# Kernel tuning notes

Measured on AMD Instinct MI355X. Metric: run time of the kernel, lower is better.

## Reference

```python
"""Hybrid parallel-branch decoder block (Griffin-style gated merge) with two causal token mixers.

Inputs:
  x          (BATCH, SEQ, D_MODEL)  residual stream
  norm_g     (DEPTH, D_MODEL)       pre-RMSNorm gains
  w_in       (DEPTH, D_MODEL, IN_WIDTH) single combined input projection
  qnorm_a/knorm_a, qnorm_b/knorm_b (DEPTH, HEAD_DIM) QK-norm gains
  sinks_a    (DEPTH, A_Q_HEADS)     learned attention-sink logits of mixer A
  rel_bias   (N_BUCKETS, A_Q_HEADS + B_HEADS) T5 relative-position bias, shared by all layers
  w_proj_a   (DEPTH, A_WIDTH, D_MODEL), w_proj_b (DEPTH, B_WIDTH, D_MODEL) branch projections
  w_out      (DEPTH, D_MODEL, D_MODEL) output projection
Output: (BATCH, SEQ, D_MODEL)

Per layer: h = RMSNorm(x); one projection h @ w_in is split into
  mixer A: sliding-window (128) GQA with per-head sinks, banded 128-blocks, + SiLU gate path
  mixer B: DSA-style indexer top-k sparse attention (gathered keys), + SiLU gate path
  per-channel sigmoid merge gates (one per branch)
  y = x + W_out( g_A * P_A(attnA * silu(zA)) + g_B * P_B(attnB * silu(zB)) )
"""
import math
import jax, jax.numpy as jnp
from jax import lax
import numpy as np

D_MODEL = 1024
BATCH = 8
SEQ = 2048
DEPTH = 1

HEAD_DIM = 64
A_Q_HEADS = 8
A_KV_HEADS = 2
A_GROUPS = A_Q_HEADS // A_KV_HEADS
A_WIDTH = A_Q_HEADS * HEAD_DIM
B_HEADS = 8
B_WIDTH = B_HEADS * HEAD_DIM
IDX_HEADS = 8
IDX_DIM = 32
WINDOW = 128
BLOCK = 128
TOPK_MAX = 256
N_BUCKETS = 32
MAX_DISTANCE = 128
RMS_EPS = 1e-6
SPLIT_SIZES = (
    A_WIDTH,
    A_KV_HEADS * HEAD_DIM,
    A_KV_HEADS * HEAD_DIM,
    A_WIDTH,
    B_WIDTH,
    B_WIDTH,
    B_WIDTH,
    B_WIDTH,
    IDX_HEADS * IDX_DIM,
    IDX_DIM,
    IDX_HEADS,
    2 * D_MODEL,
)
IN_WIDTH = sum(SPLIT_SIZES)


def rms_norm(x, g):
    xf = x.astype(jnp.float32)
    xf = xf * lax.rsqrt(jnp.mean(xf * xf, axis=-1, keepdims=True) + RMS_EPS)
    return (xf * g.astype(jnp.float32)).astype(x.dtype)


def t5_bucket(n):
    """Causal T5 bucket of distance n = t - s (>= 0): 16 exact, 16 log-spaced up to MAX_DISTANCE."""
    n = jnp.maximum(n, 0)
    max_exact = N_BUCKETS // 2
    nf = jnp.maximum(n, 1).astype(jnp.float32)
    large = max_exact + (jnp.log(nf / max_exact) / math.log(MAX_DISTANCE / max_exact)
                         * (N_BUCKETS - max_exact)).astype(jnp.int32)
    large = jnp.minimum(large, N_BUCKETS - 1)
    return jnp.where(n < max_exact, n, large)


def swa_sink_attention(q, k, v, sinks, table_a):
    """q (B,S,HQ,D); k,v (B,S,HKV,D); sinks (HQ,); table_a (N_BUCKETS,HQ) -> (B,S,HQ*D)."""
    B, S = q.shape[0], q.shape[1]
    nb = S // BLOCK
    qb = q.reshape(B, nb, BLOCK, A_KV_HEADS, A_GROUPS, HEAD_DIM)

    def band(t):
        tp = jnp.pad(t, ((0, 0), (BLOCK, 0), (0, 0), (0, 0)))
        prev = tp[:, :S].reshape(B, nb, BLOCK, A_KV_HEADS, HEAD_DIM)
        cur = t.reshape(B, nb, BLOCK, A_KV_HEADS, HEAD_DIM)
        return jnp.concatenate([prev, cur], axis=2)

    kb, vb = band(k), band(v)
    scores = jnp.einsum('bnqhgd,bnkhd->bnhgqk', qb, kb,
                        preferred_element_type=jnp.float32) * (HEAD_DIM ** -0.5)
    t_loc = jnp.arange(BLOCK)[:, None]
    s_loc = jnp.arange(2 * BLOCK)[None, :]
    dist = t_loc + BLOCK - s_loc
    bias = table_a.astype(jnp.float32)[t5_bucket(dist)]
    bias = bias.transpose(2, 0, 1).reshape(A_KV_HEADS, A_GROUPS, BLOCK, 2 * BLOCK)
    blk = jnp.arange(nb)[:, None, None]
    valid = (dist >= 0) & (dist < WINDOW) & (blk * BLOCK - BLOCK + s_loc >= 0)
    scores = jnp.where(valid[None, :, None, None], scores + bias, -jnp.inf)
    sink = jnp.broadcast_to(
        sinks.astype(jnp.float32).reshape(A_KV_HEADS, A_GROUPS)[None, None, :, :, None, None],
        scores.shape[:-1] + (1,))
    probs = jax.nn.softmax(jnp.concatenate([scores, sink], axis=-1), axis=-1)[..., :-1]
    out = jnp.einsum('bnhgqk,bnkhd->bnqhgd', probs.astype(v.dtype), vb)
    return out.reshape(B, S, A_Q_HEADS * HEAD_DIM)


def dsa_attention(q, k, v, q_idx, k_idx, w_idx, table_b):
    """q,k,v (B,S,H,D); q_idx (B,S,HI,DI); k_idx (B,S,DI); w_idx (B,S,HI) -> (B,S,H*D)."""
    B, S = q.shape[0], q.shape[1]
    nb = S // BLOCK
    top_k = min(TOPK_MAX, S // 4)
    k_flat = k.reshape(B, S, B_HEADS * HEAD_DIM)
    v_flat = v.reshape(B, S, B_HEADS * HEAD_DIM)
    key_pos = jnp.arange(S)
    gather = jax.vmap(lambda table, ix: table[ix])

    def one_block(args):
        i, qblk, qiblk, wblk = args
        t = i * BLOCK + jnp.arange(BLOCK)
        dots = jnp.einsum('bqhe,bse->bqhs', qiblk, k_idx,
                          preferred_element_type=jnp.float32) * (IDX_DIM ** -0.5)
        w = wblk.astype(jnp.float32) * (IDX_HEADS ** -0.5)
        score_idx = jnp.einsum('bqh,bqhs->bqs', w, jax.nn.relu(dots))
        causal = key_pos[None, :] <= t[:, None]
        score_idx = jnp.where(causal[None], score_idx, -jnp.inf)
        _, idx = lax.top_k(score_idx, top_k)
        valid = idx <= t[None, :, None]
        kg = gather(k_flat, idx).reshape(B, BLOCK, top_k, B_HEADS, HEAD_DIM)
        vg = gather(v_flat, idx).reshape(B, BLOCK, top_k, B_HEADS, HEAD_DIM)
        sc = jnp.einsum('bqhd,bqkhd->bhqk', qblk, kg,
                        preferred_element_type=jnp.float32) * (HEAD_DIM ** -0.5)
        bias = table_b.astype(jnp.float32)[t5_bucket(t[None, :, None] - idx)]
        sc = jnp.where(valid[:, None], sc + bias.transpose(0, 3, 1, 2), -jnp.inf)
        p = jax.nn.softmax(sc, axis=-1)
        return jnp.einsum('bhqk,bqkhd->bqhd', p.astype(v.dtype), vg)

    def to_blocks(t):
        return jnp.moveaxis(t.reshape((B, nb, BLOCK) + t.shape[2:]), 1, 0)

    outs = lax.map(one_block, (jnp.arange(nb), to_blocks(q), to_blocks(q_idx), to_blocks(w_idx)))
    return jnp.moveaxis(outs, 0, 1).reshape(B, S, B_HEADS * HEAD_DIM)


def setup_inputs(seed: int = 0) -> dict:
    key = jax.random.key(seed)
    ks = jax.random.split(key, 12)
    f32 = jnp.float32
    return {
        "x": jax.random.normal(ks[0], (BATCH, SEQ, D_MODEL), f32),
        "norm_g": 1.0 + 0.05 * jax.random.normal(ks[1], (DEPTH, D_MODEL), f32),
        "w_in": jax.random.normal(ks[2], (DEPTH, D_MODEL, IN_WIDTH), f32) * D_MODEL ** -0.5,
        "qnorm_a": 1.0 + 0.05 * jax.random.normal(ks[3], (DEPTH, HEAD_DIM), f32),
        "knorm_a": 1.0 + 0.05 * jax.random.normal(ks[4], (DEPTH, HEAD_DIM), f32),
        "sinks_a": 0.5 * jax.random.normal(ks[5], (DEPTH, A_Q_HEADS), f32),
        "qnorm_b": 1.0 + 0.05 * jax.random.normal(ks[6], (DEPTH, HEAD_DIM), f32),
        "knorm_b": 1.0 + 0.05 * jax.random.normal(ks[7], (DEPTH, HEAD_DIM), f32),
        "rel_bias": 0.5 * jax.random.normal(ks[8], (N_BUCKETS, A_Q_HEADS + B_HEADS), f32),
        "w_proj_a": jax.random.normal(ks[9], (DEPTH, A_WIDTH, D_MODEL), f32) * A_WIDTH ** -0.5,
        "w_proj_b": jax.random.normal(ks[10], (DEPTH, B_WIDTH, D_MODEL), f32) * B_WIDTH ** -0.5,
        "w_out": jax.random.normal(ks[11], (DEPTH, D_MODEL, D_MODEL), f32) * D_MODEL ** -0.5,
    }


def reference(x, norm_g, w_in, qnorm_a, knorm_a, sinks_a, qnorm_b, knorm_b, rel_bias,
              w_proj_a, w_proj_b, w_out):
    B, S = x.shape[0], x.shape[1]
    offsets = [int(o) for o in np.cumsum(SPLIT_SIZES)[:-1]]
    table_a = rel_bias[:, :A_Q_HEADS]
    table_b = rel_bias[:, A_Q_HEADS:]
    for l in range(DEPTH):
        h = rms_norm(x, norm_g[l])
        proj = jnp.einsum('bsd,de->bse', h, w_in[l])
        (qa, ka, va, za, qb, kb, vb, zb, qi, ki, wi, gates) = jnp.split(proj, offsets, axis=-1)
        qa = rms_norm(qa.reshape(B, S, A_Q_HEADS, HEAD_DIM), qnorm_a[l])
        ka = rms_norm(ka.reshape(B, S, A_KV_HEADS, HEAD_DIM), knorm_a[l])
        va = va.reshape(B, S, A_KV_HEADS, HEAD_DIM)
        ya = swa_sink_attention(qa, ka, va, sinks_a[l], table_a) * jax.nn.silu(za)
        qb = rms_norm(qb.reshape(B, S, B_HEADS, HEAD_DIM), qnorm_b[l])
        kb = rms_norm(kb.reshape(B, S, B_HEADS, HEAD_DIM), knorm_b[l])
        vb = vb.reshape(B, S, B_HEADS, HEAD_DIM)
        qi = qi.reshape(B, S, IDX_HEADS, IDX_DIM)
        yb = dsa_attention(qb, kb, vb, qi, ki, wi, table_b) * jax.nn.silu(zb)
        g = jax.nn.sigmoid(gates.astype(jnp.float32)).astype(x.dtype)
        merged = (g[..., :D_MODEL] * jnp.einsum('bse,ed->bsd', ya, w_proj_a[l])
                  + g[..., D_MODEL:] * jnp.einsum('bse,ed->bsd', yb, w_proj_b[l]))
        x = x + jnp.einsum('bsd,de->bse', merged, w_out[l])
    return x
```

## Files before the change

### kernel.hip

```cpp
#include <hip/hip_runtime.h>
#include <hip/hip_cooperative_groups.h>
#include <cstdio>
#include <cstdint>
namespace cg = cooperative_groups;

#define LAS __attribute__((address_space(3)))
typedef _Float16 h16;
typedef _Float16 h16x2 __attribute__((ext_vector_type(2)));
typedef _Float16 h16x4 __attribute__((ext_vector_type(4)));
typedef _Float16 h16x8 __attribute__((ext_vector_type(8)));
typedef float f32x2 __attribute__((ext_vector_type(2)));
typedef float f32x4 __attribute__((ext_vector_type(4)));
typedef float f32x16 __attribute__((ext_vector_type(16)));
typedef unsigned u32x2 __attribute__((ext_vector_type(2)));
typedef unsigned u32x4 __attribute__((ext_vector_type(4)));
typedef short s16x4 __attribute__((ext_vector_type(4)));

__device__ __forceinline__ unsigned pkh(float lo, float hi) { const f32x2 v = {lo, hi}; const h16x2 h = __builtin_convertvector(v, h16x2); return __builtin_bit_cast(unsigned, h); }
__device__ __forceinline__ float sigmoidf_fast(float g) { g = fminf(fmaxf(g, -30.f), 30.f); return __builtin_amdgcn_rcpf(1.0f + __builtin_amdgcn_exp2f(-1.4426950408889634f * g)); }

constexpr int NBATCH = 8, SEQ = 2048, DM = 1024, MROWS = NBATCH * SEQ, INW = 5672;
constexpr int IDXP = 304;
constexpr float RMS_EPS = 1e-6f, LOG2E = 1.4426950408889634f, QSCALE = 0.125f * 1.4426950408889634f;
constexpr float HSCALE = 16.f, WSCALE = 64.f, INV_HW = 1.0f / (16.f * 64.f);
// ... 281 lines not shown
        sum = 0u; cnt = 0u; mine = 0u;
#pragma unroll
        for (unsigned j = 0; j < 16; ++j) { const unsigned c = xb_ld(&bar[XB_XCNT(j)]); sum += c; cnt += (c > 0u) ? 1u : 0u; mine = (j == x) ? c : mine; }
        if (sum == G) break;
        __builtin_amdgcn_s_sleep(1);
        if ((++sp & 255u) == 0u) { if (xb_ld(&bar[XB_TMO])) break; if (sp > XB_SPIN_CAP) { atomicAdd(&bar[XB_TMO], 1u); break; } }
    }
    nloc = mine > 0u ? mine : 1u; nx = cnt > 0u ? cnt : 1u;
}

__device__ __forceinline__ void xcd_barrier(const XcdBarrier& b) {
    asm volatile("s_waitcnt vmcnt(0)" ::: "memory");
    __syncthreads();
    if (threadIdx.x == 0) {
        unsigned* bar = b.bar;
        __builtin_amdgcn_s_waitcnt(0);
        unsigned nloc = b.st[0], nx = b.st[1];
        if (nloc == 0u) { xcd_barrier_complete(bar, b.x, nloc, nx); b.st[0] = nloc; b.st[1] = nx; }
        const unsigned old = xb_add(&bar[XB_XSUB(b.x)], 1u);
        const unsigned gen = old / nloc;
        if (old + 1u == (gen + 1u) * nloc) {
            __builtin_amdgcn_fence(__ATOMIC_RELEASE, "agent");
            asm volatile("s_waitcnt vmcnt(0)" ::: "memory");
            const unsigned og = xb_add(&bar[XB_TOP], 1u);
            const unsigned tg = og / nx;
            if (og + 1u == (tg + 1u) * nx) xb_add(&bar[XB_TOPGEN], 1u);
            else XB_SPIN(xb_ld(&bar[XB_TOPGEN]) == tg, bar);
            __builtin_amdgcn_fence(__ATOMIC_ACQUIRE, "agent");
            xb_add(&bar[XB_XGEN(b.x)], 1u);
            asm volatile("s_waitcnt vmcnt(0)" ::: "memory");
        } else {
            XB_SPIN(xb_ld(&bar[XB_XGEN(b.x)]) == gen, bar);
            __builtin_amdgcn_fence(__ATOMIC_ACQUIRE, "agent");
            asm volatile("s_waitcnt vmcnt(0)" ::: "memory");
        }
    }
    __syncthreads();
}

struct Frame {
    LAS unsigned char* lds;
    int tid, lane, wave, vcu, G;
    unsigned char* ws;
    const float *x, *norm_g, *w_in, *qna, *kna, *sinks, *qnb, *knb, *relb, *wpa, *wpb, *wout;
    float* out;
};

__device__ __forceinline__ float wave_sum(float v) {
#pragma unroll
    for (int o = 1; o < 64; o <<= 1) v += __shfl_xor(v, o);
    return v;
}
__device__ __forceinline__ int t5_bucket(int n) {
    if (n < 16) return n < 0 ? 0 : n;
    const int l = 16 + (int)(logf((float)n * 0.0625f) / logf(8.0f) * 16.0f);
    return l > 31 ? 31 : l;
}

__device__ __forceinline__ int win_src_col(int n) { return n < 3328 ? n : (n < 5376 ? n + 296 : (n < 5672 ? n - 2048 : -1)); }
template <bool INPROJ>
__device__ __forceinline__ void p0_transpose_item(const float* W, int srcN, int k0, int n0, h16* WT, int ldk, int kdst0, LAS float* scr, int lane, float scale) {
    const int n = n0 + (lane & 31); const int col = INPROJ ? win_src_col(n) : n;
#pragma unroll 8
    for (int i = 0; i < 32; ++i) { const int kk = 2 * i + (lane >> 5); scr[kk * 33 + (lane & 31)] = (col >= 0) ? W[(size_t)(k0 + kk) * srcN + col] * scale : 0.f; }
    LDS_WAIT(); asm volatile("" ::: "memory");
    const int c = lane & 7;
#pragma unroll
    for (int j = 0; j < 4; ++j) { const int nn = (lane >> 3) + 8 * j; const LAS float* s = scr + (8 * c) * 33 + nn;
        float v[8];
#pragma unroll
        for (int e = 0; e < 8; ++e) v[e] = s[e * 33];
        u32x4 o; o.x = pkh(v[0], v[1]); o.y = pkh(v[2], v[3]); o.z = pkh(v[4], v[5]); o.w = pkh(v[6], v[7]);
        *(u32x4*)(WT + (size_t)(n0 + nn) * ldk + kdst0 + k0 + 8 * c) = o;
        if (INPROJ && n0 >= 5376) {
            float r[8];
#pragma unroll
            for (int e = 0; e < 8; ++e) r[e] = v[e] - (float)(h16)v[e];
            u32x4 q; q.x = pkh(r[0], r[1]); q.y = pkh(r[2], r[3]); q.z = pkh(r[4], r[5]); q.w = pkh(r[6], r[7]);
            *(u32x4*)(WT + (size_t)(n0 + nn + 512) * ldk + kdst0 + k0 + 8 * c) = q;
        } }
    LDS_WAIT(); asm volatile("" ::: "memory");
}
__device__ __forceinline__ void p0_norm_row(const float* xrow, const float* g, h16* orow, int lane) {
    f32x4 v[4]; float s = 0.f;
#pragma unroll
    for (int j = 0; j < 4; ++j) { v[j] = *((const f32x4*)xrow + lane + 64 * j); s += (v[j].x * v[j].x + v[j].y * v[j].y) + (v[j].z * v[j].z + v[j].w * v[j].w); }
    const float r = rsqrtf(wave_sum(s) * (1.0f / DM) + RMS_EPS);
#pragma unroll
    for (int j = 0; j < 4; ++j) { const f32x4 gg = *((const f32x4*)g + lane + 64 * j); const f32x4 hv = v[j] * r * gg * HSCALE;
        const h16 h0 = (h16)hv.x, h1 = (h16)hv.y, h2 = (h16)hv.z, h3 = (h16)hv.w;
        u32x2 hi, lo; hi.x = pkh(hv.x, hv.y); hi.y = pkh(hv.z, hv.w);
        lo.x = pkh(hv.x - (float)h0, hv.y - (float)h1); lo.y = pkh(hv.z - (float)h2, hv.w - (float)h3);
        *((u32x2*)(orow + 1024) + lane + 64 * j) = hi; *((u32x2*)orow + lane + 64 * j) = lo; }
}
__device__ __forceinline__ void p0_prologue(Frame& F) {
    LAS float* scr = (LAS float*)(F.lds + F.wave * 16384);
    const int gw = F.vcu * NWAVES + F.wave, NGW = F.G * NWAVES;
    h16* Win = (h16*)(F.ws + WS_WIN); h16* Wp = (h16*)(F.ws + WS_WP); h16* Wo = (h16*)(F.ws + WS_WO);
    constexpr int I_IN = 16 * 184, I_P = 8 * 32, I_O = 16 * 32;
    constexpr int NITEMS = I_IN + 2 * I_P + I_O;
    for (int it = gw; it < NITEMS; it += NGW) {
        int r = it;
        if (r < I_IN) { p0_transpose_item<true>(F.w_in, INW, 64 * (r / 184), 32 * (r % 184), Win, 1024, 0, scr, F.lane, WSCALE); continue; } r -= I_IN;
        if (r < I_P) { p0_transpose_item<false>(F.wpa, DM, 64 * (r / 32), 32 * (r % 32), Wp, 1024, 0, scr, F.lane, 1.f); continue; } r -= I_P;
        if (r < I_P) { p0_transpose_item<false>(F.wpb, DM, 64 * (r / 32), 32 * (r % 32), Wp, 1024, 512, scr, F.lane, 1.f); continue; } r -= I_P;
        p0_transpose_item<false>(F.wout, DM, 64 * (r / 32), 32 * (r % 32), Wo, 1024, 0, scr, F.lane, 1.f);
    }
    h16* H2 = (h16*)(F.ws + WS_H2);
    for (int m = gw; m < MROWS; m += NGW) p0_norm_row(F.x + (size_t)m * DM, F.norm_g, H2 + (size_t)m * 2048, F.lane);
}

__device__ __forceinline__ void headnorm_pass(Frame& F, h16* buf, int pitch, int ncols, const float* gain, float scale) {
    const int cpr = ncols / 8;
    const size_t total = (size_t)MROWS * cpr;
    const size_t gl = (size_t)(F.vcu * NTHREADS + F.tid), NG = (size_t)F.G * NTHREADS;
    const int c8 = (int)(gl & 7);
    float gn[8];
#pragma unroll
    for (int e = 0; e < 8; ++e) gn[e] = gain[c8 * 8 + e] * scale;
    for (size_t ci = gl; ci < total; ci += NG) {
        const size_t row = ci / cpr; const int ch = (int)(ci % cpr);
        h16* p = buf + row * pitch + ch * 8;
        const h16x8 v = *(const h16x8*)p; float f[8]; float ss = 0.f;
#pragma unroll
        for (int e = 0; e < 8; ++e) { f[e] = (float)v[e]; ss += f[e] * f[e]; }
        ss += __shfl_xor(ss, 1); ss += __shfl_xor(ss, 2); ss += __shfl_xor(ss, 4);
        const float r = rsqrtf(ss * (1.0f / 64.0f) + RMS_EPS);
        u32x4 o; o.x = pkh(f[0] * r * gn[0], f[1] * r * gn[1]); o.y = pkh(f[2] * r * gn[2], f[3] * r * gn[3]); o.z = pkh(f[4] * r * gn[4], f[5] * r * gn[5]); o.w = pkh(f[6] * r * gn[6], f[7] * r * gn[7]);
        *(u32x4*)p = o;
    }
}

constexpr size_t WS_QH = 32 * MiB, WS_QL = 40 * MiB, WS_KH = 48 * MiB, WS_KL = 49 * MiB, WS_WI = 50 * MiB;
__device__ __forceinline__ void idx_prepass(Frame& F) {
    const float* I1 = (const float*)(F.ws + WS_IDX); const float* I2 = (const float*)(F.ws + WS_IDX + IDX_BYTES); const float* I3 = (const float*)(F.ws + WS_IDX + 2 * IDX_BYTES);
    const int gw = F.vcu * NWAVES + F.wave, NGW = F.G * NWAVES, l = F.lane;
    for (int m = gw; m < MROWS; m += NGW) {
        if (l < 37) {
            const size_t o = (size_t)m * IDXP + 8 * l;
            const f32x4 a0 = *(const f32x4*)(I1 + o), a1 = *(const f32x4*)(I1 + o + 4), b0 = *(const f32x4*)(I2 + o), b1 = *(const f32x4*)(I2 + o + 4), c0 = *(const f32x4*)(I3 + o), c1 = *(const f32x4*)(I3 + o + 4);
            const f32x4 s0 = (a0 + b0) + c0, s1 = (a1 + b1) + c1;
            if (l < 36) {
                float v[8] = {s0[0] * 16.f, s0[1] * 16.f, s0[2] * 16.f, s0[3] * 16.f, s1[0] * 16.f, s1[1] * 16.f, s1[2] * 16.f, s1[3] * 16.f}; float r[8];
#pragma unroll
                for (int e = 0; e < 8; ++e) r[e] = v[e] - (float)(h16)v[e];
                u32x4 hi, lo; hi.x = pkh(v[0], v[1]); hi.y = pkh(v[2], v[3]); hi.z = pkh(v[4], v[5]); hi.w = pkh(v[6], v[7]);
                lo.x = pkh(r[0], r[1]); lo.y = pkh(r[2], r[3]); lo.z = pkh(r[4], r[5]); lo.w = pkh(r[6], r[7]);
                if (l < 32) { *(u32x4*)((h16*)(F.ws + WS_QH) + (size_t)m * 256 + 8 * l) = hi; *(u32x4*)((h16*)(F.ws + WS_QL) + (size_t)m * 256 + 8 * l) = lo; }
                else { *(u32x4*)((h16*)(F.ws + WS_KH) + (size_t)m * 32 + 8 * (l - 32)) = hi; *(u32x4*)((h16*)(F.ws + WS_KL) + (size_t)m * 32 + 8 * (l - 32)) = lo; }
            } else { float* w = (float*)(F.ws + WS_WI) + (size_t)m * 8; *(f32x4*)w = s0; *(f32x4*)(w + 4) = s1; }
        }
    }
}
constexpr int IX_HIST = 0, IX_ST = 65536, IX_OMASK = 65536 + 1024, IX_TMASK = IX_OMASK + 4096;
__device__ __forceinline__ void idx_item(Frame& F, int b, int g) {
    const int tid = F.tid, lane = F.lane, wid = F.wave, tok = lane & 15, fq = lane >> 4;
    const int t0 = g * 16;
    unsigned* gmask = (unsigned*)(F.ws + WS_MASK) + (size_t)(b * SEQ + t0) * 64;
    if (g < 16) {
        for (int i = tid; i < 1024; i += NTHREADS) { const int tk = i >> 6, w = i & 63, t = t0 + tk, lo = w * 32;
            gmask[i] = (t >= lo + 31) ? 0xffffffffu : (t >= lo ? ((2u << (t - lo)) - 1u) : 0u); }
        return;
    }
    LAS unsigned* hist = (LAS unsigned*)(F.lds + IX_HIST);
    LAS unsigned* st = (LAS unsigned*)(F.lds + IX_ST);
    LAS unsigned* omask = (LAS unsigned*)(F.lds + IX_OMASK);
    LAS unsigned* tmask = (LAS unsigned*)(F.lds + IX_TMASK);
    const int ntile = g + 1;
    const size_t qrow = (size_t)(b * SEQ + t0 + tok);
    h16x8 qhi[8], qlo[8];
#pragma unroll
    for (int h = 0; h < 8; ++h) { qhi[h] = *(const h16x8*)((const h16*)(F.ws + WS_QH) + qrow * 256 + h * 32 + fq * 8); qlo[h] = *(const h16x8*)((const h16*)(F.ws + WS_QL) + qrow * 256 + h * 32 + fq * 8); }
    const f32x4 w0 = *(const f32x4*)((const float*)(F.ws + WS_WI) + qrow * 8), w1 = *(const f32x4*)((const float*)(F.ws + WS_WI) + qrow * 8 + 4);
    const float wv[8] = {w0[0], w0[1], w0[2], w0[3], w1[0], w1[1], w1[2], w1[3]};
    if (tid < 16) { st[96 + tid] = 0xffffffffu; st[112 + tid] = 0u; } if (tid == 0) st[128] = 0u;
    for (int i = tid; i < 2048; i += NTHREADS) omask[i] = 0u;
    unsigned key[16][4];
    unsigned kmin = 0xffffffffu, kmax = 0u;
    const h16* khb = (const h16*)(F.ws + WS_KH) + (size_t)(b * SEQ + tok) * 32 + fq * 8; const h16* klb = (const h16*)(F.ws + WS_KL) + (size_t)(b * SEQ + tok) * 32 + fq * 8;
#pragma unroll
    for (int i = 0; i < 16; ++i) {
        int tile = wid + 8 * i; asm volatile("" : "+s"(tile));
        if (tile < ntile) {
            unsigned toff = (unsigned)tile * (16u * 32u); asm volatile("" : "+v"(toff));
            const h16x8 khi = *(const h16x8*)(khb + toff), klo = *(const h16x8*)(klb + toff);
            f32x4 sc = {0.f, 0.f, 0.f, 0.f};
#pragma unroll
            for (int h = 0; h < 8; ++h) {
                f32x4 a = __builtin_amdgcn_mfma_f32_16x16x32_f16(khi, qhi[h], (f32x4){0.f, 0.f, 0.f, 0.f}, 0, 0, 0);
                a = __builtin_amdgcn_mfma_f32_16x16x32_f16(khi, qlo[h], a, 0, 0, 0);
                a = __builtin_amdgcn_mfma_f32_16x16x32_f16(klo, qhi[h], a, 0, 0, 0);
#pragma unroll
                for (int r = 0; r < 4; ++r) sc[r] = fmaf(wv[h], fmaxf(a[r], 0.f), sc[r]);
            }
#pragma unroll
            for (int r = 0; r < 4; ++r) { const int s = tile * 16 + 4 * fq + r; const unsigned u = __float_as_uint(sc[r] + 0.0f);
                const unsigned k = (u >> 31) ? ~u : (u | 0x80000000u); const bool valid = s <= t0 + tok;
                key[i][r] = valid ? k : 0u; if (valid) { kmin = min(kmin, k); kmax = max(kmax, k); } }
        } else {
#pragma unroll
            for (int r = 0; r < 4; ++r) key[i][r] = 0u;
        }
        asm volatile("" ::: "memory");
    }
    __syncthreads();
    kmin = min(kmin, (unsigned)__shfl_xor((int)kmin, 16)); kmin = min(kmin, (unsigned)__shfl_xor((int)kmin, 32));
    kmax = max(kmax, (unsigned)__shfl_xor((int)kmax, 16)); kmax = max(kmax, (unsigned)__shfl_xor((int)kmax, 32));
    if (fq == 0) { atomicMin((unsigned*)&st[96 + tok], kmin); atomicMax((unsigned*)&st[112 + tok], kmax); }
    __syncthreads();
    if (tid < 16) { const unsigned lo = st[96 + tid], span = st[112 + tid] - lo; st[tid] = lo; st[16 + tid] = span; st[32 + tid] = span >= 1024u ? (unsigned)(22 - __clz((int)span)) : 0u; st[48 + tid] = 256u; }
    for (int round = 0; round < 8; ++round) {
#pragma unroll
        for (int i = 0; i < 8; ++i) *(LAS u32x4*)(F.lds + IX_HIST + tid * 16 + i * 8192) = (u32x4){0u, 0u, 0u, 0u};
        __syncthreads();
        const unsigned done = st[128];
        if (!((done >> tok) & 1u)) {
            const unsigned lo = st[tok], span = st[16 + tok], shift = st[32 + tok];
#pragma unroll
            for (int i = 0; i < 16; ++i) {
                int tile = wid + 8 * i; asm volatile("" : "+s"(tile));
                if (tile < ntile) {
#pragma unroll
                    for (int r = 0; r < 4; ++r) { const unsigned k = key[i][r]; if (k >= lo && k - lo <= span) atomicAdd((unsigned*)&hist[tok * 1024 + ((k - lo) >> shift)], 1u); }
                }
            }
        }
        __syncthreads();
#pragma unroll 1
        for (int tt = 0; tt < 2; ++tt) {
            const int tk = 2 * wid + tt;
            if (!((done >> tk) & 1u)) {
                const LAS u32x4* hp = (const LAS u32x4*)(hist + tk * 1024 + 16 * lane);
                const u32x4 c0 = hp[0], c1 = hp[1], c2 = hp[2], c3 = hp[3];
                const unsigned cnt[16] = {c0.x, c0.y, c0.z, c0.w, c1.x, c1.y, c1.z, c1.w, c2.x, c2.y, c2.z, c2.w, c3.x, c3.y, c3.z, c3.w};
                unsigned s = 0;
#pragma unroll
                for (int e = 0; e < 16; ++e) s += cnt[e];
                unsigned v = s;
#pragma unroll
                for (int o = 1; o < 64; o <<= 1) { const unsigned tmp = (unsigned)__shfl_down((int)v, o); if (lane + o < 64) v += tmp; }
                const unsigned above = v - s, need = st[48 + tk];
                if (above < need && need <= above + s) {
                    unsigned cum = above, bstar = 0, rr = 0, cb = 0; bool found = false;
#pragma unroll
                    for (int e = 15; e >= 0; --e) { const unsigned c = cnt[e]; if (!found && cum + c >= need) { found = true; bstar = 16u * lane + e; rr = need - cum; cb = c; } if (!found) cum += c; }
                    const unsigned lo = st[tk], shift = st[32 + tk];
                    const unsigned newlo = lo + (bstar << shift);
                    if (cb == rr) { st[64 + tk] = newlo; st[80 + tk] = 0u; atomicOr((unsigned*)&st[128], 1u << tk); }
                    else if (shift == 0u) { st[64 + tk] = newlo; st[80 + tk] = rr; atomicOr((unsigned*)&st[128], 1u << tk); }
                    else { st[tk] = newlo; st[16 + tk] = (1u << shift) - 1u; st[32 + tk] = shift > 10u ? shift - 10u : 0u; st[48 + tk] = rr; }
                }
            }
        }
        __syncthreads();
        if (st[128] == 0xffffu) break;
    }
    {
        const unsigned T = st[64 + tok], tr = st[80 + tok];
#pragma unroll
        for (int i = 0; i < 16; ++i) {
            int tile = wid + 8 * i; asm volatile("" : "+s"(tile));
            if (tile < ntile) {
                unsigned nib = 0u, tnib = 0u;
#pragma unroll
                for (int r = 0; r < 4; ++r) { const unsigned k = key[i][r]; const bool sel = tr ? (k > T) : (k >= T); nib |= sel ? (1u << r) : 0u; tnib |= (tr && k == T) ? (1u << r) : 0u; }
                const int s0 = tile * 16 + 4 * fq;
                if (nib) atomicOr((unsigned*)&omask[tok * 64 + (s0 >> 5)], nib << (s0 & 31));
                if (tnib) atomicOr((unsigned*)&tmask[tok * 64 + (s0 >> 5)], tnib << (s0 & 31));
            }
        }
    }
    __syncthreads();
#pragma unroll 1
    for (int tt = 0; tt < 2; ++tt) {
        const int tk = 2 * wid + tt; const unsigned tr = st[80 + tk];
        if (tr) {
            unsigned w = tmask[tk * 64 + lane]; const unsigned pc = __popc(w);
            unsigned incl = pc;
#pragma unroll
            for (int o = 1; o < 64; o <<= 1) { const unsigned tmp = (unsigned)__shfl_up((int)incl, o); if (lane >= o) incl += tmp; }
            const unsigned before = incl - pc;
            unsigned n = before >= tr ? 0u : min(tr - before, pc), kept = 0u;
            while (n) { const unsigned bit = w & (0u - w); kept |= bit; w ^= bit; --n; }
            if (kept) omask[tk * 64 + lane] |= kept;
        }
    }
    __syncthreads();
    for (int i = tid; i < 1024; i += NTHREADS) gmask[i] = omask[i];
    __syncthreads();
}
__device__ __forceinline__ void p2_norm_phase(Frame& F) {
    headnorm_pass(F, (h16*)(F.ws + WS_QA), 512, 512, F.qna, QSCALE);
    headnorm_pass(F, (h16*)(F.ws + WS_KVA), 256, 128, F.kna, 1.f);
    headnorm_pass(F, (h16*)(F.ws + WS_QB), 512, 512, F.qnb, QSCALE);
    headnorm_pass(F, (h16*)(F.ws + WS_KB), 512, 512, F.knb, 1.f);
    idx_prepass(F);
}
__device__ __forceinline__ void p3_index_phase(Frame& F) {
    for (int v = F.vcu; v < 256; v += F.G) {
        const int b = v >> 5, p = v & 31;
#pragma unroll 1
        for (int k = 0; k < 4; ++k) { const int g = (k == 0) ? p : (k == 1) ? 63 - p : (k == 2) ? 64 + p : 127 - p; idx_item(F, b, g); }
    }
}

constexpr int AT_K = 0, AT_KSZ = 64 * 144, AT_V = 2 * AT_KSZ, AT_VSZ = 64 * 192, AT_LUT = AT_V + 2 * AT_VSZ, AT_OST = AT_LUT + 320 * 4, AT_OSTSZ = 32 * 144;
static_assert(AT_OST + 8 * AT_OSTSZ <= RING_BYTES, "attention LDS");
__device__ __forceinline__ s16x4 vtr_read(const LAS unsigned char* p) { return __builtin_amdgcn_ds_read_tr16_b64_v4i16((LAS s16x4*)p); }

template <bool ISB>
__device__ __forceinline__ void attn_unit(Frame& F, int b, int h, int qb) {
    const int tid = F.tid, lane = F.lane, wid = F.wave, q = lane & 31, hi = lane >> 5;
    const int q0 = qb * 256, r0 = q0 + wid * 32, t = r0 + q;
    const size_t row = (size_t)b * SEQ + t;
    const h16* Qp; const h16* Kp; const h16* Vp; const h16* Zp; int kvpitch, ycol;
    if (ISB) { Qp = (const h16*)(F.ws + WS_QB) + h * 64; Kp = (const h16*)(F.ws + WS_KB) + h * 64; Vp = (const h16*)(F.ws + WS_VB) + h * 64; Zp = (const h16*)(F.ws + WS_ZB) + h * 64; kvpitch = 512; ycol = 512 + h * 64; }
    else     { Qp = (const h16*)(F.ws + WS_QA) + h * 64; Kp = (const h16*)(F.ws + WS_KVA) + (h >> 2) * 64; Vp = (const h16*)(F.ws + WS_KVA) + 128 + (h >> 2) * 64; Zp = (const h16*)(F.ws + WS_ZA) + h * 64; kvpitch = 256; ycol = h * 64; }
    const unsigned* mrow = (const unsigned*)(F.ws + WS_MASK) + row * 64;
    LAS float* lut = (LAS float*)(F.lds + AT_LUT);
    for (int i = tid; i < 320; i += NTHREADS) { const int dist = 223 - i; float v;
        if (ISB) v = dist < 0 ? 0.f : F.relb[t5_bucket(dist > 127 ? 127 : dist) * 16 + 8 + h] * LOG2E;
        else v = (dist >= 0 && dist < 128) ? F.relb[t5_bucket(dist) * 16 + h] * LOG2E : -INFINITY;
        lut[i] = v; }
    const float cfar = ISB ? F.relb[31 * 16 + 8 + h] * LOG2E : 0.f;
    h16x8 qr[4];
#pragma unroll
    for (int d0 = 0; d0 < 4; ++d0) qr[d0] = *(const h16x8*)(Qp + row * 512 + d0 * 16 + hi * 8);
    const int kt_lo = ISB ? 0 : (4 * qb - 2 < 0 ? 0 : 4 * qb - 2), kt_hi = 4 * qb + 3;
    const int srow = tid >> 3, sch = tid & 7;
    const h16* kg = Kp + ((size_t)b * SEQ + srow) * kvpitch + sch * 8; const h16* vg = Vp + ((size_t)b * SEQ + srow) * kvpitch + sch * 8;
    const int kst = srow * 144 + sch * 16, vst = srow * 192 + sch * 16;
    u32x4 kreg = *(const u32x4*)(kg + (size_t)kt_lo * 64 * kvpitch), vreg = *(const u32x4*)(vg + (size_t)kt_lo * 64 * kvpitch);
    u32x2 mw = {0u, 0u}, mwn = {0u, 0u};
    if (ISB) mw = *(const u32x2*)(mrow + 2 * kt_lo);
    *(LAS u32x4*)(F.lds + AT_K + kst) = kreg; *(LAS u32x4*)(F.lds + AT_V + vst) = vreg;
    __syncthreads();
    float m_run = -INFINITY, l_run = 0.f;
    f32x16 o[2];
#pragma unroll
    for (int r = 0; r < 16; ++r) { o[0][r] = 0.f; o[1][r] = 0.f; }
    const int kfo = q * 144 + hi * 16;
    const int vfo = (4 * hi + ((lane & 15) >> 2)) * 192 + ((lane >> 4) & 1) * 32 + (lane & 3) * 8;
    for (int kt = kt_lo; kt <= kt_hi; ++kt) {
        const int cur = (kt - kt_lo) & 1;
        if (kt < kt_hi) { kreg = *(const u32x4*)(kg + (size_t)(kt + 1) * 64 * kvpitch); vreg = *(const u32x4*)(vg + (size_t)(kt + 1) * 64 * kvpitch); if (ISB) mwn = *(const u32x2*)(mrow + 2 * (kt + 1)); }
        const int k0 = kt * 64;
        const bool active = ISB ? (k0 <= r0 + 31) : (k0 <= r0 + 31 && k0 + 63 >= r0 - 127);
        if (active) {
            const LAS unsigned char* kb = F.lds + AT_K + cur * AT_KSZ + kfo;
            const LAS unsigned char* vb = F.lds + AT_V + cur * AT_VSZ + vfo;
            f32x16 p0, p1;
#pragma unroll
            for (int r = 0; r < 16; ++r) { p0[r] = 0.f; p1[r] = 0.f; }
#pragma unroll
            for (int d0 = 0; d0 < 4; ++d0) {
                const h16x8 ka = *(const LAS h16x8*)(kb + d0 * 32), kc = *(const LAS h16x8*)(kb + 32 * 144 + d0 * 32);
                p0 = __builtin_amdgcn_mfma_f32_32x32x16_f16(ka, qr[d0], p0, 0, 0, 0);
                p1 = __builtin_amdgcn_mfma_f32_32x32x16_f16(kc, qr[d0], p1, 0, 0, 0);
            }
            if (ISB && (r0 - k0 - 63 >= 113)) {
#pragma unroll
                for (int r = 0; r < 16; ++r) { p0[r] += cfar; p1[r] += cfar; }
            } else {
                const LAS float* lp = lut + (223 - (t - k0 - 4 * hi));
#pragma unroll
                for (int r = 0; r < 16; ++r) { const int c = (r & 3) + 8 * (r >> 2); p0[r] += lp[c]; p1[r] += lp[32 + c]; }
            }
            if (ISB) {
                const unsigned mm0 = mw.x >> (4 * hi), mm1 = mw.y >> (4 * hi);
#pragma unroll
                for (int r = 0; r < 16; ++r) { const unsigned bit = 1u << ((r & 3) + 8 * (r >> 2)); if (!(mm0 & bit)) p0[r] = -INFINITY; if (!(mm1 & bit)) p1[r] = -INFINITY; }
            }
            float mx = fmaxf(p0[0], p1[0]);
#pragma unroll
            for (int r = 1; r < 16; ++r) mx = fmaxf(mx, fmaxf(p0[r], p1[r]));
            mx = fmaxf(mx, __shfl_xor(mx, 32));
            const float mnew = fmaxf(m_run, mx), muse = (mnew == -INFINITY) ? 0.f : mnew;
            const float alpha = __builtin_amdgcn_exp2f(m_run - muse);
            m_run = mnew;
            float sum = 0.f;
#pragma unroll
            for (int r = 0; r < 16; ++r) { p0[r] = __builtin_amdgcn_exp2f(p0[r] - muse); p1[r] = __builtin_amdgcn_exp2f(p1[r] - muse); sum += p0[r] + p1[r]; }
            l_run = l_run * alpha + sum;
#pragma unroll
            for (int r = 0; r < 16; ++r) { o[0][r] *= alpha; o[1][r] *= alpha; }
            u32x4 pk[4];
            pk[0] = (u32x4){pkh(p0[0], p0[1]), pkh(p0[2], p0[3]), pkh(p0[4], p0[5]), pkh(p0[6], p0[7])};
            pk[1] = (u32x4){pkh(p0[8], p0[9]), pkh(p0[10], p0[11]), pkh(p0[12], p0[13]), pkh(p0[14], p0[15])};
            pk[2] = (u32x4){pkh(p1[0], p1[1]), pkh(p1[2], p1[3]), pkh(p1[4], p1[5]), pkh(p1[6], p1[7])};
            pk[3] = (u32x4){pkh(p1[8], p1[9]), pkh(p1[10], p1[11]), pkh(p1[12], p1[13]), pkh(p1[14], p1[15])};
#pragma unroll
            for (int s = 0; s < 4; ++s)
#pragma unroll
                for (int d1 = 0; d1 < 2; ++d1) {
                    const s16x4 lo4 = vtr_read(vb + (16 * s) * 192 + d1 * 64), hi4 = vtr_read(vb + (16 * s + 8) * 192 + d1 * 64);
                    const h16x4 lf = __builtin_bit_cast(h16x4, lo4), hf = __builtin_bit_cast(h16x4, hi4);
                    const h16x8 vf = {lf[0], lf[1], lf[2], lf[3], hf[0], hf[1], hf[2], hf[3]};
                    o[d1] = __builtin_amdgcn_mfma_f32_32x32x16_f16(vf, __builtin_bit_cast(h16x8, pk[s]), o[d1], 0, 0, 0);
                }
        }
        if (kt < kt_hi) { *(LAS u32x4*)(F.lds + AT_K + (cur ^ 1) * AT_KSZ + kst) = kreg; *(LAS u32x4*)(F.lds + AT_V + (cur ^ 1) * AT_VSZ + vst) = vreg; mw = mwn; }
        __syncthreads();
    }
    l_run += __shfl_xor(l_run, 32);
    if (!ISB) l_run += __builtin_amdgcn_exp2f(F.sinks[h] * LOG2E - m_run);
    const float inv = 1.0f / l_run;
    LAS unsigned char* ost = F.lds + AT_OST + wid * AT_OSTSZ;
#pragma unroll
    for (int d1 = 0; d1 < 2; ++d1)
#pragma unroll
        for (int g4 = 0; g4 < 4; ++g4) { u32x2 w; w.x = pkh(o[d1][4 * g4] * inv, o[d1][4 * g4 + 1] * inv); w.y = pkh(o[d1][4 * g4 + 2] * inv, o[d1][4 * g4 + 3] * inv);
            *(LAS u32x2*)(ost + q * 144 + (32 * d1 + 8 * g4 + 4 * hi) * 2) = w; }
    LDS_WAIT(); asm volatile("" ::: "memory");
    h16* Yp = (h16*)(F.ws + WS_Y);
#pragma unroll
    for (int i = 0; i < 4; ++i) { const int rr = i * 8 + (lane >> 3), ch = lane & 7; const size_t grow = (size_t)b * SEQ + r0 + rr;
        const h16x8 ov = *(const LAS h16x8*)(ost + rr * 144 + ch * 16); const h16x8 zv = *(const h16x8*)(Zp + grow * 512 + ch * 8);
        float y[8];
#pragma unroll
        for (int e = 0; e < 8; ++e) { const float z = (float)zv[e]; y[e] = (float)ov[e] * z * sigmoidf_fast(z); }
        u32x4 w; w.x = pkh(y[0], y[1]); w.y = pkh(y[2], y[3]); w.z = pkh(y[4], y[5]); w.w = pkh(y[6], y[7]);
        *(u32x4*)(Yp + grow * 1024 + ycol + ch * 8) = w; }
    __syncthreads();
}
__device__ __forceinline__ void p4_attention_phase(Frame& F) {
    for (int v = F.vcu; v < 256; v += F.G) {
        const int bh = v >> 2, j = v & 3, b = bh >> 3, h = bh & 7;
        attn_unit<true>(F, b, h, 7 - j); attn_unit<true>(F, b, h, j);
        attn_unit<false>(F, b, h, 2 * j); attn_unit<false>(F, b, h, 2 * j + 1);
    }
}

struct Args { const float* in[12]; float* out; unsigned char* ws; int ph_lo, ph_hi; };
constexpr int N_PHASES = 7;
__global__ void __launch_bounds__(NTHREADS, 2) mk_fwd(Args args) {
    extern __shared__ __attribute__((aligned(16))) unsigned char lds_raw[];
    cg::grid_group grid = cg::this_grid();
    Frame F;
    F.lds = (LAS unsigned char*)lds_raw;
    F.tid = threadIdx.x; F.lane = F.tid & 63; F.wave = __builtin_amdgcn_readfirstlane(F.tid >> 6);
    F.G = gridDim.x; { const int bx = blockIdx.x; F.vcu = (F.G % 8 == 0) ? (bx % 8) * (F.G / 8) + bx / 8 : bx; }
    F.ws = args.ws;
    F.x = args.in[0]; F.norm_g = args.in[1]; F.w_in = args.in[2]; F.qna = args.in[3]; F.kna = args.in[4]; F.sinks = args.in[5];
    F.qnb = args.in[6]; F.knb = args.in[7]; F.relb = args.in[8]; F.wpa = args.in[9]; F.wpb = args.in[10]; F.wout = args.in[11]; F.out = args.out;
    const int lo = args.ph_lo, hi = args.ph_hi;
    if (lo < 0) grid.sync();
    if (F.tid < 64) ((LAS unsigned*)(F.lds + RING_BYTES))[F.tid] = 0u;
    __syncthreads();
    XcdBarrier bar = xcd_barrier_post((unsigned*)(F.ws + WS_CTL), (volatile LAS unsigned*)(F.lds + RING_BYTES) + 8);
#ifdef ONLY_PH
#define IN(k) ((k) == ONLY_PH && lo <= (k) && (k) < hi)
#else
#define IN(k) (lo <= (k) && (k) < hi)
#endif
#ifdef PROBE_SYNC2
#define SEAM(k) do { if (IN(k) && IN((k) + 1)) { xcd_barrier(bar); xcd_barrier(bar); } } while (0)
#else
#define SEAM(k) do { if (IN(k) && IN((k) + 1)) xcd_barrier(bar); } while (0)
#endif
    if (IN(0)) { p0_prologue(F); }
    SEAM(0);
    if (IN(1)) {
        pg8::GemmIn g{(const h16*)(F.ws + WS_H2), (const h16*)(F.ws + WS_WIN), 2048, 1024};
        pg8::StaticOrder S; S.init(MROWS, 27 * 256, F.G, (int)blockIdx.x);
        pg8::EpiIn E{F.ws, (h16*)F.out};
        pg8::gemm_phase<pg8::EpiIn, pg8::StaticOrder, pg8::GemmIn, true, true>(F.lds, g, S, E);
    }
    SEAM(1);
    if (IN(2)) { p2_norm_phase(F); }
    SEAM(2);
    if (IN(3)) { p3_index_phase(F); }
    SEAM(3);
    if (IN(4)) { p4_attention_phase(F); }
    SEAM(4);
    if (IN(5)) {
        pg8::GemmPlain g{(const h16*)(F.ws + WS_Y), (const h16*)(F.ws + WS_WP), 1024, 1024};
        pg8::StaticOrder S; S.init(MROWS, DM, F.G, (int)blockIdx.x);
        pg8::EpiMerge E{(const h16*)F.out, (h16*)(F.ws + WS_MG)};
        pg8::gemm_phase<pg8::EpiMerge, pg8::StaticOrder, pg8::GemmPlain, true, true>(F.lds, g, S, E);
    }
    SEAM(5);
    if (IN(6)) {
        pg8::GemmPlain g{(const h16*)(F.ws + WS_MG), (const h16*)(F.ws + WS_WO), 1024, 1024};
        pg8::StaticOrder S; S.init(MROWS, DM, F.G, (int)blockIdx.x);
        pg8::EpiOut E{F.x, F.out};
        pg8::gemm_phase<pg8::EpiOut, pg8::StaticOrder, pg8::GemmPlain, true, true>(F.lds, g, S, E);
    }
#undef IN
#undef SEAM
}

extern "C" void kernel_launch(void* const* d_in, const int* in_sizes, int n_in, void* d_out, int out_size, void* d_ws, size_t ws_size, hipStream_t stream) {
    static int grid = 0;
    if (grid == 0) {
        if (n_in != 12 || in_sizes[0] != MROWS * DM || out_size != MROWS * DM || ws_size < WS_END) { fprintf(stderr, "kernel_launch: unexpected problem (n_in %d, ws %zu)\n", n_in, ws_size); grid = -1; return; }
        int dev = 0, cus = 0, per_cu = 0;
        hipGetDevice(&dev); hipDeviceGetAttribute(&cus, hipDeviceAttributeMultiprocessorCount, dev);
        hipFuncSetAttribute((const void*)mk_fwd, hipFuncAttributeMaxDynamicSharedMemorySize, LDS_BYTES);
        hipOccupancyMaxActiveBlocksPerMultiprocessor(&per_cu, (const void*)mk_fwd, NTHREADS, LDS_BYTES);
        (void)hipGetLastError();
        if (per_cu < 1) { fprintf(stderr, "kernel_launch: occupancy query says %d blocks/CU\n", per_cu); per_cu = 1; }
        grid = cus;
        if (grid > 256) grid = 256;
    }
    if (grid < 0) return;
    (void)hipMemsetAsync((char*)d_ws + WS_CTL, 0, CTL_BYTES, stream);
    Args a{};
    for (int i = 0; i < 12; ++i) a.in[i] = (const float*)d_in[i];
    a.out = (float*)d_out; a.ws = (unsigned char*)d_ws;
#ifdef PROBE_PH
    {
        void* kargs[] = {&a};
        a.ph_lo = 0; a.ph_hi = PROBE_PH + 1;
        (void)hipLaunchCooperativeKernel((const void*)mk_fwd, dim3(grid), dim3(NTHREADS), kargs, LDS_BYTES, stream);
        (void)hipMemsetAsync((char*)d_ws + WS_CTL, 0, CTL_BYTES, stream);
#ifdef PROBE_SPLIT_ONLY
        a.ph_lo = PROBE_PH + 1; a.ph_hi = N_PHASES;
#else
        a.ph_lo = PROBE_PH; a.ph_hi = N_PHASES;
#endif
        (void)hipLaunchCooperativeKernel((const void*)mk_fwd, dim3(grid), dim3(NTHREADS), kargs, LDS_BYTES, stream);
    }
#else
    {
        a.ph_lo = 0; a.ph_hi = N_PHASES;
        void* kargs[] = {&a};
        hipError_t e = hipLaunchCooperativeKernel((const void*)mk_fwd, dim3(grid), dim3(NTHREADS), kargs, LDS_BYTES, stream);
        if (e != hipSuccess) fprintf(stderr, "cooperative launch failed: %s (grid %d)\n", hipGetErrorString(e), grid);
    }
#endif
}
```

Before: 698.8 us.

## Fuse QK RMSNorm into attention tiles, prefetch indexer keys, pad histogram rows

Removes the separate head-norm passes over Q and K and instead normalises Q in registers when it is loaded and K per tile just before it is written to LDS inside the attention unit. This drops a full read/write pass of the Q/K activations from the norm phase, but K tiles are re-normalised redundantly for every query block and head that uses them. The indexer scoring loop now software-prefetches the next key tile, and the histogram rows are padded to 1028 entries, likely to reduce LDS bank conflicts on the atomics.

```diff
diff --git a/kernel.hip b/kernel.hip
--- a/kernel.hip
+++ b/kernel.hip
@@ -457,7 +457,8 @@
         }
     }
 }
-constexpr int IX_HIST = 0, IX_ST = 65536, IX_OMASK = 65536 + 1024, IX_TMASK = IX_OMASK + 4096;
+constexpr int HROW = 1028;
+constexpr int IX_HIST = 0, IX_ST = 66560, IX_OMASK = IX_ST + 1024, IX_TMASK = IX_OMASK + 4096;
 __device__ __forceinline__ void idx_item(Frame& F, int b, int g) {
     const int tid = F.tid, lane = F.lane, wid = F.wave, tok = lane & 15, fq = lane >> 4;
     const int t0 = g * 16;
@@ -482,13 +483,16 @@
     for (int i = tid; i < 2048; i += NTHREADS) omask[i] = 0u;
     unsigned key[16][4];
     unsigned kmin = 0xffffffffu, kmax = 0u;
+    h16x8 khn = {}, kln = {};
     const h16* khb = (const h16*)(F.ws + WS_KH) + (size_t)(b * SEQ + tok) * 32 + fq * 8; const h16* klb = (const h16*)(F.ws + WS_KL) + (size_t)(b * SEQ + tok) * 32 + fq * 8;
+    if (wid < ntile) { khn = *(const h16x8*)(khb + wid * 512); kln = *(const h16x8*)(klb + wid * 512); }
 #pragma unroll
     for (int i = 0; i < 16; ++i) {
         int tile = wid + 8 * i; asm volatile("" : "+s"(tile));
         if (tile < ntile) {
-            unsigned toff = (unsigned)tile * (16u * 32u); asm volatile("" : "+v"(toff));
-            const h16x8 khi = *(const h16x8*)(khb + toff), klo = *(const h16x8*)(klb + toff);
+            const h16x8 khi = khn, klo = kln;
+            if (tile + 8 < ntile) { unsigned toff = (unsigned)(tile + 8) * (16u * 32u); asm volatile("" : "+v"(toff));
+                khn = *(const h16x8*)(khb + toff); kln = *(const h16x8*)(klb + toff); }
             f32x4 sc = {0.f, 0.f, 0.f, 0.f};
 #pragma unroll
             for (int h = 0; h < 8; ++h) {
@@ -506,7 +510,6 @@
 #pragma unroll
             for (int r = 0; r < 4; ++r) key[i][r] = 0u;
         }
-        asm volatile("" ::: "memory");
     }
     __syncthreads();
     kmin = min(kmin, (unsigned)__shfl_xor((int)kmin, 16)); kmin = min(kmin, (unsigned)__shfl_xor((int)kmin, 32));
@@ -516,7 +519,7 @@
     if (tid < 16) { const unsigned lo = st[96 + tid], span = st[112 + tid] - lo; st[tid] = lo; st[16 + tid] = span; st[32 + tid] = span >= 1024u ? (unsigned)(22 - __clz((int)span)) : 0u; st[48 + tid] = 256u; }
     for (int round = 0; round < 8; ++round) {
 #pragma unroll
-        for (int i = 0; i < 8; ++i) *(LAS u32x4*)(F.lds + IX_HIST + tid * 16 + i * 8192) = (u32x4){0u, 0u, 0u, 0u};
+        for (int i = 0; i < 9; ++i) { const int o = tid * 16 + i * 8192; if (o < 16 * HROW * 4) *(LAS u32x4*)(F.lds + IX_HIST + o) = (u32x4){0u, 0u, 0u, 0u}; }
         __syncthreads();
         const unsigned done = st[128];
         if (!((done >> tok) & 1u)) {
@@ -526,7 +529,7 @@
                 int tile = wid + 8 * i; asm volatile("" : "+s"(tile));
                 if (tile < ntile) {
 #pragma unroll
-                    for (int r = 0; r < 4; ++r) { const unsigned k = key[i][r]; if (k >= lo && k - lo <= span) atomicAdd((unsigned*)&hist[tok * 1024 + ((k - lo) >> shift)], 1u); }
+                    for (int r = 0; r < 4; ++r) { const unsigned k = key[i][r]; if (k >= lo && k - lo <= span) atomicAdd((unsigned*)&hist[tok * HROW + ((k - lo) >> shift)], 1u); }
                 }
             }
         }
@@ -535,7 +538,7 @@
         for (int tt = 0; tt < 2; ++tt) {
             const int tk = 2 * wid + tt;
             if (!((done >> tk) & 1u)) {
-                const LAS u32x4* hp = (const LAS u32x4*)(hist + tk * 1024 + 16 * lane);
+                const LAS u32x4* hp = (const LAS u32x4*)(hist + tk * HROW + 16 * lane);
                 const u32x4 c0 = hp[0], c1 = hp[1], c2 = hp[2], c3 = hp[3];
                 const unsigned cnt[16] = {c0.x, c0.y, c0.z, c0.w, c1.x, c1.y, c1.z, c1.w, c2.x, c2.y, c2.z, c2.w, c3.x, c3.y, c3.z, c3.w};
                 unsigned s = 0;
@@ -594,13 +597,7 @@
     for (int i = tid; i < 1024; i += NTHREADS) gmask[i] = omask[i];
     __syncthreads();
 }
-__device__ __forceinline__ void p2_norm_phase(Frame& F) {
-    headnorm_pass(F, (h16*)(F.ws + WS_QA), 512, 512, F.qna, QSCALE);
-    headnorm_pass(F, (h16*)(F.ws + WS_KVA), 256, 128, F.kna, 1.f);
-    headnorm_pass(F, (h16*)(F.ws + WS_QB), 512, 512, F.qnb, QSCALE);
-    headnorm_pass(F, (h16*)(F.ws + WS_KB), 512, 512, F.knb, 1.f);
-    idx_prepass(F);
-}
+__device__ __forceinline__ void p2_norm_phase(Frame& F) { idx_prepass(F); }
 __device__ __forceinline__ void p3_index_phase(Frame& F) {
     for (int v = F.vcu; v < 256; v += F.G) {
         const int b = v >> 5, p = v & 31;
@@ -629,8 +626,27 @@
         lut[i] = v; }
     const float cfar = ISB ? F.relb[31 * 16 + 8 + h] * LOG2E : 0.f;
     h16x8 qr[4];
-#pragma unroll
-    for (int d0 = 0; d0 < 4; ++d0) qr[d0] = *(const h16x8*)(Qp + row * 512 + d0 * 16 + hi * 8);
+    {   const float* qg = ISB ? F.qnb : F.qna; float ss = 0.f;
+#pragma unroll
+        for (int d0 = 0; d0 < 4; ++d0) { qr[d0] = *(const h16x8*)(Qp + row * 512 + d0 * 16 + hi * 8);
+#pragma unroll
+            for (int e = 0; e < 8; ++e) { const float f = (float)qr[d0][e]; ss += f * f; } }
+        ss += __shfl_xor(ss, 32);
+        const float rq = rsqrtf(ss * (1.0f / 64.0f) + RMS_EPS) * QSCALE;
+#pragma unroll
+        for (int d0 = 0; d0 < 4; ++d0) { const f32x4 g0 = *(const f32x4*)(qg + d0 * 16 + hi * 8), g1 = *(const f32x4*)(qg + d0 * 16 + hi * 8 + 4);
+            u32x4 w; w.x = pkh((float)qr[d0][0] * rq * g0[0], (float)qr[d0][1] * rq * g0[1]); w.y = pkh((float)qr[d0][2] * rq * g0[2], (float)qr[d0][3] * rq * g0[3]);
+            w.z = pkh((float)qr[d0][4] * rq * g1[0], (float)qr[d0][5] * rq * g1[1]); w.w = pkh((float)qr[d0][6] * rq * g1[2], (float)qr[d0][7] * rq * g1[3]);
+            qr[d0] = __builtin_bit_cast(h16x8, w); } }
+    float kgn[8];
+    {   const float* kgp = (ISB ? F.knb : F.kna) + (tid & 7) * 8; const f32x4 g0 = *(const f32x4*)kgp, g1 = *(const f32x4*)(kgp + 4);
+        kgn[0] = g0[0]; kgn[1] = g0[1]; kgn[2] = g0[2]; kgn[3] = g0[3]; kgn[4] = g1[0]; kgn[5] = g1[1]; kgn[6] = g1[2]; kgn[7] = g1[3]; }
+#define KNORM(KR) do { const h16x8 kv_ = __builtin_bit_cast(h16x8, KR); float f_[8]; float ss_ = 0.f; \
+        _Pragma("unroll") for (int e = 0; e < 8; ++e) { f_[e] = (float)kv_[e]; ss_ += f_[e] * f_[e]; } \
+        ss_ += __shfl_xor(ss_, 1); ss_ += __shfl_xor(ss_, 2); ss_ += __shfl_xor(ss_, 4); \
+        const float rk_ = rsqrtf(ss_ * (1.0f / 64.0f) + RMS_EPS); \
+        KR.x = pkh(f_[0] * rk_ * kgn[0], f_[1] * rk_ * kgn[1]); KR.y = pkh(f_[2] * rk_ * kgn[2], f_[3] * rk_ * kgn[3]); \
+        KR.z = pkh(f_[4] * rk_ * kgn[4], f_[5] * rk_ * kgn[5]); KR.w = pkh(f_[6] * rk_ * kgn[6], f_[7] * rk_ * kgn[7]); } while (0)
     const int kt_lo = ISB ? 0 : (4 * qb - 2 < 0 ? 0 : 4 * qb - 2), kt_hi = 4 * qb + 3;
     const int srow = tid >> 3, sch = tid & 7;
     const h16* kg = Kp + ((size_t)b * SEQ + srow) * kvpitch + sch * 8; const h16* vg = Vp + ((size_t)b * SEQ + srow) * kvpitch + sch * 8;
@@ -638,6 +654,7 @@
     u32x4 kreg = *(const u32x4*)(kg + (size_t)kt_lo * 64 * kvpitch), vreg = *(const u32x4*)(vg + (size_t)kt_lo * 64 * kvpitch);
     u32x2 mw = {0u, 0u}, mwn = {0u, 0u};
     if (ISB) mw = *(const u32x2*)(mrow + 2 * kt_lo);
+    KNORM(kreg);
     *(LAS u32x4*)(F.lds + AT_K + kst) = kreg; *(LAS u32x4*)(F.lds + AT_V + vst) = vreg;
     __syncthreads();
     float m_run = -INFINITY, l_run = 0.f;
@@ -704,7 +721,7 @@
                     o[d1] = __builtin_amdgcn_mfma_f32_32x32x16_f16(vf, __builtin_bit_cast(h16x8, pk[s]), o[d1], 0, 0, 0);
                 }
         }
-        if (kt < kt_hi) { *(LAS u32x4*)(F.lds + AT_K + (cur ^ 1) * AT_KSZ + kst) = kreg; *(LAS u32x4*)(F.lds + AT_V + (cur ^ 1) * AT_VSZ + vst) = vreg; mw = mwn; }
+        if (kt < kt_hi) { KNORM(kreg); *(LAS u32x4*)(F.lds + AT_K + (cur ^ 1) * AT_KSZ + kst) = kreg; *(LAS u32x4*)(F.lds + AT_V + (cur ^ 1) * AT_VSZ + vst) = vreg; mw = mwn; }
         __syncthreads();
     }
     l_run += __shfl_xor(l_run, 32);
@@ -727,6 +744,7 @@
         u32x4 w; w.x = pkh(y[0], y[1]); w.y = pkh(y[2], y[3]); w.z = pkh(y[4], y[5]); w.w = pkh(y[6], y[7]);
         *(u32x4*)(Yp + grow * 1024 + ycol + ch * 8) = w; }
     __syncthreads();
+#undef KNORM
 }
 __device__ __forceinline__ void p4_attention_phase(Frame& F) {
     for (int v = F.vcu; v < 256; v += F.G) {
```

Result: faster. 677.7 us (-3.0%).
